# Performance work log

Hardware: AMD Instinct MI355X
Metric: run time of the kernel (lower is better)

Reference implementation:

```python
import math
import jax, jax.numpy as jnp
from jax import lax
import numpy as np

D_MODEL = 1024
BATCH = 4
SEQ = 4096
DEPTH = 1
DEC_BATCH = 32
DEC_SEQ = 4
PAST_LEN = 8192
PAGE_SIZE = 128

HEAD_DIM = 64
NSA_HEADS = 8
NSA_KV_HEADS = 2
NSA_GROUP = NSA_HEADS // NSA_KV_HEADS
CMP_LEN = 32
CMP_STRIDE = 16
CMP_RATIO = CMP_LEN // CMP_STRIDE
CMP_HIDDEN = 64
SLC_BLOCK = 64
SLC_RATIO = SLC_BLOCK // CMP_STRIDE
N_SELECT = 16
WINDOW = 512
Q_BLOCK = 128
N_KV_SLOTS = 6
GLA_HEADS = 4
GLA_DK = 64
GLA_DV = 128
GLA_LOWRANK = 16
GLA_NORMALIZER = 16.0
GLA_CHUNK = 32
N_BUCKETS = 32
MAX_DISTANCE = 128
D_FF = ((8 * D_MODEL + 767) // 768) * 256
D_PLE = 256
EPS = 1e-6
NEG_INF = -1e30
FORCED_SCORE = 1e9

NSA_Q_DIM = NSA_HEADS * HEAD_DIM
NSA_KV_DIM = N_KV_SLOTS * NSA_KV_HEADS * HEAD_DIM
NSA_GATE_DIM = 3 * NSA_HEADS
GLA_QK_DIM = GLA_HEADS * GLA_DK
GLA_V_DIM = GLA_HEADS * GLA_DV
MIX_WIDTH = NSA_Q_DIM + GLA_V_DIM
IN_SPLITS = (NSA_Q_DIM, NSA_KV_DIM, NSA_GATE_DIM, GLA_QK_DIM, GLA_QK_DIM, GLA_V_DIM, GLA_LOWRANK, GLA_V_DIM)
IN_DIM = sum(IN_SPLITS)


def rmsnorm(x, g):
    xf = x.astype(jnp.float32)
    xf = xf * lax.rsqrt(jnp.mean(xf * xf, axis=-1, keepdims=True) + EPS)
    return xf.astype(x.dtype) * g


def t5_bucket(dist):
    n = jnp.maximum(dist, 0)
    max_exact = N_BUCKETS // 2
    nf = jnp.maximum(n, 1).astype(jnp.float32)
    large = max_exact + (jnp.log(nf / max_exact) / math.log(MAX_DISTANCE / max_exact)
                         * (N_BUCKETS - max_exact)).astype(jnp.int32)
    large = jnp.minimum(large, N_BUCKETS - 1)
    return jnp.where(n < max_exact, n, large)


def split_projection(xn, w_in):
    B, T, _ = xn.shape
    offs = np.cumsum(IN_SPLITS)[:-1].tolist()
    q_n, kv, gt, q_g, k_g, v_g, lr, g_g = jnp.split(xn @ w_in, offs, axis=-1)
    q_n = q_n.reshape(B, T, NSA_KV_HEADS, NSA_GROUP, HEAD_DIM)
    kv = kv.reshape(B, T, N_KV_SLOTS, NSA_KV_HEADS, HEAD_DIM)
    gt = jax.nn.sigmoid(gt).reshape(B, T, 3, NSA_KV_HEADS, NSA_GROUP, 1)
    q_g = q_g.reshape(B, T, GLA_HEADS, GLA_DK) * (GLA_DK ** -0.5)
    k_g = k_g.reshape(B, T, GLA_HEADS, GLA_DK)
    v_g = v_g.reshape(B, T, GLA_HEADS, GLA_DV)
    g_g = g_g.reshape(B, T, GLA_HEADS, GLA_DV)
    return q_n, kv, gt, q_g, k_g, v_g, lr, g_g


def compress_rows(rows, pe, w1, w2):
    B, T, G, HD = rows.shape
    nb = T // CMP_STRIDE
    sub = rows[:, :nb * CMP_STRIDE].reshape(B, nb, CMP_STRIDE, G, HD)
    pe_r = pe.reshape(CMP_RATIO, CMP_STRIDE, HD)
    w1_r = w1.reshape(CMP_RATIO, CMP_STRIDE, HD, CMP_HIDDEN)
    n_cmp = nb - CMP_RATIO + 1
    h = sum(jnp.einsum('bnsgd,sdh->bngh', sub[:, j:j + n_cmp] + pe_r[j][:, None, :], w1_r[j])
            for j in range(CMP_RATIO))
    return jnp.einsum('bngh,hd->bngd', jax.nn.gelu(h), w2)


def nsa_query_block(q, pos, k_cmp, v_cmp, k_slc, v_slc, rel_bias):
    B, Q, G, R, _ = q.shape
    scale = HEAD_DIM ** -0.5
    n_cmp = k_cmp.shape[1]
    n_slc = k_slc.shape[2]
    blk_end = jnp.arange(n_cmp, dtype=jnp.int32) * CMP_STRIDE + (CMP_LEN - 1)
    dist_c = pos[:, None] - blk_end[None, :]
    vis_c = (dist_c >= 0)[None, :, :, None, None]
    bias_c = rel_bias[t5_bucket(dist_c)].reshape(Q, n_cmp, G, R)
    s_c = jnp.einsum('bqgrd,bngd->bqngr', q, k_cmp).astype(jnp.float32) * scale + bias_c
    p_c = jax.nn.softmax(jnp.where(vis_c, s_c, NEG_INF), axis=2) * vis_c
    o_cmp = jnp.einsum('bqngr,bngd->bqgrd', p_c.astype(v_cmp.dtype), v_cmp)
    imp = jnp.swapaxes(p_c.sum(-1), 2, 3)
    lead = CMP_RATIO - 1
    total = SLC_RATIO * n_slc + lead
    imp = jnp.pad(imp, ((0, 0), (0, 0), (0, 0), (lead, total - lead - n_cmp)))
    span = SLC_RATIO * (n_slc - 1) + 1
    imp_slc = sum(imp[..., m - n + lead: m - n + lead + span: SLC_RATIO]
                  for m in range(SLC_RATIO) for n in range(CMP_RATIO))
    blk = jnp.arange(n_slc, dtype=jnp.int32)[None, :]
    cur = (pos // SLC_BLOCK)[:, None]
    vis_s = blk * SLC_BLOCK <= pos[:, None]
    forced = (blk == 0) | (blk == cur) | (blk == cur - 1)
    score = jnp.where(forced[None, :, None], FORCED_SCORE,
                      jnp.where(vis_s[None, :, None], imp_slc, -1.0))
    n_sel = min(N_SELECT, n_slc)
    _, idx = lax.top_k(score, n_sel)
    b_idx = jnp.arange(B)[:, None, None, None]
    g_idx = jnp.arange(G)[None, None, :, None]
    n_keys = n_sel * SLC_BLOCK
    ks = k_slc[b_idx, g_idx, idx].reshape(B, Q, G, n_keys, HEAD_DIM)
    vs = v_slc[b_idx, g_idx, idx].reshape(B, Q, G, n_keys, HEAD_DIM)
    key_pos = (idx[..., None] * SLC_BLOCK + jnp.arange(SLC_BLOCK, dtype=jnp.int32)).reshape(B, Q, G, n_keys)
    dist_s = pos[None, :, None, None] - key_pos
    table_g = rel_bias.reshape(N_BUCKETS, G, R).transpose(1, 0, 2)
    bias_s = table_g[g_idx, t5_bucket(dist_s)]
    s_s = jnp.einsum('bqgrd,bqgkd->bqgkr', q, ks).astype(jnp.float32) * scale + bias_s
    p_s = jax.nn.softmax(jnp.where((dist_s >= 0)[..., None], s_s, NEG_INF), axis=3)
    o_slc = jnp.einsum('bqgkr,bqgkd->bqgrd', p_s.astype(vs.dtype), vs)
    return o_cmp, o_slc


def nsa_global(q, pos, rows, cmp_pe, cmp_w1, cmp_w2, rel_bias, q_block):
    B, T = rows.shape[:2]
    k_cmp = compress_rows(rows[:, :, 0], cmp_pe[0], cmp_w1[0], cmp_w2[0])
    v_cmp = compress_rows(rows[:, :, 1], cmp_pe[1], cmp_w1[1], cmp_w2[1])
    n_slc = -(-T // SLC_BLOCK)
    slc = jnp.pad(rows[:, :, 2:4], ((0, 0), (0, n_slc * SLC_BLOCK - T), (0, 0), (0, 0), (0, 0)))
    slc = slc.reshape(B, n_slc, SLC_BLOCK, 2, NSA_KV_HEADS, HEAD_DIM).transpose(3, 0, 4, 1, 2, 5)
    Q = q.shape[1]
    nqb = Q // q_block
    qb = jnp.swapaxes(q.reshape(B, nqb, q_block, NSA_KV_HEADS, NSA_GROUP, HEAD_DIM), 0, 1)
    pb = pos.reshape(nqb, q_block)
    o_cmp, o_slc = lax.map(
        lambda a: nsa_query_block(a[0], a[1], k_cmp, v_cmp, slc[0], slc[1], rel_bias), (qb, pb))
    o_cmp = jnp.swapaxes(o_cmp, 0, 1).reshape(B, Q, NSA_KV_HEADS, NSA_GROUP, HEAD_DIM)
    o_slc = jnp.swapaxes(o_slc, 0, 1).reshape(B, Q, NSA_KV_HEADS, NSA_GROUP, HEAD_DIM)
    return o_cmp, o_slc


def window_attend(q, k, v, q_pos, k_pos, rel_bias):
    B, N, Q, G, R, _ = q.shape
    K = k.shape[2]
    dist = q_pos[:, :, None] - k_pos[:, None, :]
    valid = ((dist >= 0) & (dist < WINDOW) & (k_pos[:, None, :] >= 0))[None, :, :, :, None, None]
    bias = rel_bias[t5_bucket(dist)].reshape(N, Q, K, G, R)
    s = jnp.einsum('bnqgrd,bnkgd->bnqkgr', q, k).astype(jnp.float32) * (HEAD_DIM ** -0.5) + bias
    p = jax.nn.softmax(jnp.where(valid, s, NEG_INF), axis=3)
    return jnp.einsum('bnqkgr,bnkgd->bnqgrd', p.astype(v.dtype), v)


def gla_chunked(q, k, v, log_a, s0):
    B, T, H, _ = q.shape
    DV = v.shape[-1]
    C = min(GLA_CHUNK, T)
    nc = -(-T // C)
    pad = nc * C - T

    def blocks(a):
        a = jnp.pad(a.astype(jnp.float32), ((0, 0), (0, pad), (0, 0), (0, 0)))
        return jnp.swapaxes(a.reshape(B, nc, C, H, a.shape[-1]), 0, 1)

    causal = jnp.tril(jnp.ones((C, C), dtype=bool))

    def step(S, blk):
        qc, kc, vc, ac = blk
        b = jnp.cumsum(ac, axis=1)
        qe = qc * jnp.exp(b)
        ke = kc * jnp.exp(-b)
        att = jnp.where(causal, jnp.einsum('bihd,bjhd->bhij', qe, ke), 0.0)
        o = jnp.einsum('bhij,bjhv->bihv', att, vc) + jnp.einsum('bihd,bhdv->bihv', qe, S)
        b_last = b[:, -1]
        kd = kc * jnp.exp(b_last[:, None] - b)
        S = S * jnp.exp(b_last)[..., None] + jnp.einsum('bjhd,bjhv->bhdv', kd, vc)
        return S, o

    S, o = lax.scan(step, s0.astype(jnp.float32), (blocks(q), blocks(k), blocks(v), blocks(log_a)))
    o = jnp.swapaxes(o, 0, 1).reshape(B, nc * C, H, DV)[:, :T]
    return o, S


def gla_branch(q_g, k_g, v_g, lr, w_gk, b_gk, s0):
    B, T = q_g.shape[:2]
    log_a = jax.nn.log_sigmoid((lr @ w_gk + b_gk).astype(jnp.float32)) / GLA_NORMALIZER
    o, S = gla_chunked(q_g, k_g, v_g, log_a.reshape(B, T, GLA_HEADS, GLA_DK), s0)
    return o.astype(q_g.dtype), S


def mixer_output(o_cmp, o_slc, o_win, gates, o_gla, g_gla, gla_norm, w_o):
    B, T = o_cmp.shape[:2]
    o_nsa = (gates[:, :, 0] * o_cmp + gates[:, :, 1] * o_slc + gates[:, :, 2] * o_win).reshape(B, T, NSA_Q_DIM)
    o_g = (rmsnorm(o_gla, gla_norm) * jax.nn.silu(g_gla)).reshape(B, T, GLA_V_DIM)
    return jnp.concatenate([o_nsa, o_g], axis=-1) @ w_o


def mix_prompt(xn, w_in, cmp_pe, cmp_w1, cmp_w2, w_gk, b_gk, gla_norm, w_o, rel_bias):
    B, T, _ = xn.shape
    q_n, kv, gates, q_g, k_g, v_g, lr, g_g = split_projection(xn, w_in)
    pos = jnp.arange(T, dtype=jnp.int32)
    o_cmp, o_slc = nsa_global(q_n, pos, kv[:, :, :4], cmp_pe, cmp_w1, cmp_w2, rel_bias, min(Q_BLOCK, T))
    nb = T // Q_BLOCK
    nwb = WINDOW // Q_BLOCK
    wk = jnp.pad(kv[:, :, 4:], ((0, 0), (nwb * Q_BLOCK, 0), (0, 0), (0, 0), (0, 0)))
    wk = wk.reshape(B, nb + nwb, Q_BLOCK, 2, NSA_KV_HEADS, HEAD_DIM)
    band = jnp.concatenate([wk[:, j:j + nb] for j in range(nwb + 1)], axis=2)
    k_pos = (jnp.arange(nb, dtype=jnp.int32)[:, None] - nwb) * Q_BLOCK + jnp.arange((nwb + 1) * Q_BLOCK, dtype=jnp.int32)[None, :]
    o_win = window_attend(q_n.reshape(B, nb, Q_BLOCK, NSA_KV_HEADS, NSA_GROUP, HEAD_DIM),
                          band[:, :, :, 0], band[:, :, :, 1], pos.reshape(nb, Q_BLOCK), k_pos, rel_bias)
    o_win = o_win.reshape(B, T, NSA_KV_HEADS, NSA_GROUP, HEAD_DIM)
    s0 = jnp.zeros((B, GLA_HEADS, GLA_DK, GLA_DV), jnp.float32)
    o_gla, s_new = gla_branch(q_g, k_g, v_g, lr, w_gk, b_gk, s0)
    out = mixer_output(o_cmp, o_slc, o_win, gates, o_gla, g_g, gla_norm, w_o)
# ... rest of the reference not shown
```

## Files before the change

kernel.hip:

```cpp
#include <hip/hip_runtime.h>
#include <cstdio>
#include <cstdint>

constexpr int DM = 1024, TP = 16384, TS = 128, MTOT = TP + TS, MPAD = 16640, SEQ = 4096, NBATCH = 4, DBATCH = 32, DSEQ = 4, PAST = 8192;
constexpr int NPROJ = 3072, DFF = 2816, DPLE = 256, NGU = 2 * DFF;
constexpr int C_QN = 0, C_KV = 512, C_WIN = 1024, C_GT = 1280, C_QG = 1304, C_KG = 1560, C_VG = 1816, C_LR = 2328, C_GG = 2344, NIN = 2856;
constexpr float EPS = 1e-6f;
constexpr size_t O_Y = 0, O_KV = (size_t)MTOT * 1024, O_WINP = O_KV + (size_t)MTOT * 512, O_WINS = O_WINP + 4 * 512 * 256,
                 O_GLAP = O_WINS + (size_t)32 * 512 * 256, O_GLAS = O_GLAP + 4 * 4 * 64 * 128, O_END = O_GLAS + (size_t)32 * 4 * 64 * 128;
namespace pg8 {
#define PG8_LAS __attribute__((address_space(3)))
typedef unsigned short bf16_t;
typedef short bf16x8 __attribute__((ext_vector_type(8)));
typedef float f32x4 __attribute__((ext_vector_type(4)));
typedef unsigned u32x4 __attribute__((ext_vector_type(4)));
constexpr int BM = 256, BK = 64, HALF = 128, HTB = HALF * BK * 2  , STAGE_BYTES = 8 * HTB, NXCD = 8, WGM = 8;

__host__ __device__ __forceinline__ int lds_byte(int r, int c) { const int st = (r >> 4) * 2 + (c >> 5), rr = r & 15, cc = c & 31, ob = rr * 64 + cc * 2; return st * 1024 + (ob ^ (((ob >> 9) & 1) << 5)); }
__host__ __device__ __forceinline__ void stage_rc(int b, int& R, int& C) { const int st = b / 1024, sb = b % 1024, swz = sb ^ (((sb >> 9) & 1) << 5); R = (st >> 1) * 16 + swz / 64; C = (st & 1) * 32 + (swz % 64) / 2; }
__host__ __device__ __forceinline__ int perm32(int rho) { const int n = rho >> 4, i = rho & 15; return 8 * (i >> 2) + 4 * n + (i & 3); }

struct Unit { int pm, pn; };
struct Gemm { const bf16_t* A; const bf16_t* Bt; int M, N, K; };

// ... 383 lines not shown
            __builtin_amdgcn_fence(__ATOMIC_ACQUIRE, "agent");
            xb_add(&bar[XB_XGEN(b.x)], 1u);
            asm volatile("s_waitcnt vmcnt(0)" ::: "memory");
        } else {
            XB_SPIN(xb_ld(&bar[XB_XGEN(b.x)]) == gen, bar);
            __builtin_amdgcn_fence(__ATOMIC_ACQUIRE, "agent");
            asm volatile("s_waitcnt vmcnt(0)" ::: "memory");
        }
    }
    __syncthreads();
}

struct Args { const float* in[26]; float* out; unsigned char* ws; int ph_lo, ph_hi; };
struct Frame {
    LAS unsigned char* lds;
    int tid, lane, wave, vcu, G;
};
__device__ __forceinline__ int hw_lane() { int l; asm volatile("v_mbcnt_lo_u32_b32 %0, -1, 0\n\tv_mbcnt_hi_u32_b32 %0, -1, %0" : "=v"(l)); return l; }
__device__ __forceinline__ int opaque(int x) { asm volatile("" : "+v"(x)); return x; }
__device__ __forceinline__ float wave_sum(float v) {
#pragma unroll
    for (int o = 1; o < 64; o <<= 1) v += __shfl_xor(v, o);
    return v;
}
__device__ __forceinline__ void p0_tr_item(const float* W, int ldw, int K, int nsrc, int nblk, bf16* WT, int mode, const float* kscale, LAS float* scr, int item, int lane) {
    const int kb = item / nblk, nb = item % nblk, k0 = 64 * kb, n0 = 32 * nb;
    const int nn = n0 + (lane & 31);
#pragma unroll 8
    for (int i = 0; i < 32; ++i) { const int kk = 2 * i + (lane >> 5); float v = 0.f; if (nn < nsrc) { v = W[(size_t)(k0 + kk) * ldw + nn]; if (kscale) v *= kscale[k0 + kk]; } scr[kk * 33 + (lane & 31)] = v; }
    LDS_WAIT(); asm volatile("" ::: "memory");
    const int c = lane & 7;
#pragma unroll
    for (int j = 0; j < 4; ++j) { const int n = (lane >> 3) + 8 * j; const LAS float* s = scr + (8 * c) * 33 + n;
        v4u o; o.x = pk2(s[0 * 33], s[1 * 33]); o.y = pk2(s[2 * 33], s[3 * 33]); o.z = pk2(s[4 * 33], s[5 * 33]); o.w = pk2(s[6 * 33], s[7 * 33]);
        const int ng = n0 + n; const int drow = (mode == 0) ? ng : (256 * (ng >> 7) + (ng & 127) + (mode == 2 ? 128 : 0));
        *(GAS v4u*)(WT + (size_t)drow * K + k0 + 8 * c) = o; }
    LDS_WAIT(); asm volatile("" ::: "memory");
}
__device__ __forceinline__ void rms_row_to_bf16(const float* xrow, const float* g, bf16* orow, int lane) {
    const GAS f32x4* xr = (const GAS f32x4*)xrow + lane; const GAS f32x4* gr = (const GAS f32x4*)g + lane;
    f32x4 v[4]; float s = 0.f;
#pragma unroll
    for (int j = 0; j < 4; ++j) { v[j] = xr[64 * j]; s += (v[j].x * v[j].x + v[j].y * v[j].y) + (v[j].z * v[j].z + v[j].w * v[j].w); }
    const float rstd = 1.0f / sqrtf(wave_sum(s) * (1.f / DM) + EPS);
    GAS unsigned long long* o8 = (GAS unsigned long long*)orow + lane;
#pragma unroll
    for (int j = 0; j < 4; ++j) { const f32x4 gg = gr[64 * j];
        o8[64 * j] = (unsigned long long)pk2(v[j].x * rstd * gg.x, v[j].y * rstd * gg.y) | ((unsigned long long)pk2(v[j].z * rstd * gg.z, v[j].w * rstd * gg.w) << 32); }
}
__device__ __forceinline__ void p0_prologue(const Frame& F, const Args& A) {
    unsigned char* ws = A.ws;
    LAS float* scr = (LAS float*)(F.lds + F.wave * 16384);
    const int gw = F.vcu * NWAVES + F.wave, NGW = F.G * NWAVES, lane = F.lane;
    constexpr int I_IN = 16 * 96, I_O = 16 * 32, I_G = 16 * 88, I_D = 44 * 32, I_PG = 16 * 32, I_PL = 4 * 32, I_C1 = 2 * 32 * 2, I_C2 = 2 * 1 * 2;
    constexpr int NITEMS = I_IN + I_O + 2 * I_G + I_D + I_PG + I_PL + I_C1 + I_C2;
    for (int it = gw; it < NITEMS; it += NGW) {
        int r = it;
        if (r < I_IN) { p0_tr_item(A.in[9], NIN, 1024, NIN, 96, (bf16*)(ws + WS_WIN), 0, nullptr, scr, r, lane); continue; } r -= I_IN;
        if (r < I_O) { p0_tr_item(A.in[16], 1024, 1024, 1024, 32, (bf16*)(ws + WS_WO), 0, nullptr, scr, r, lane); continue; } r -= I_O;
        if (r < I_G) { p0_tr_item(A.in[18], DFF, 1024, DFF, 88, (bf16*)(ws + WS_WGU), 1, A.in[17], scr, r, lane); continue; } r -= I_G;
        if (r < I_G) { p0_tr_item(A.in[19], DFF, 1024, DFF, 88, (bf16*)(ws + WS_WGU), 2, A.in[17], scr, r, lane); continue; } r -= I_G;
        if (r < I_D) { p0_tr_item(A.in[20], 1024, DFF, 1024, 32, (bf16*)(ws + WS_WDN), 0, nullptr, scr, r, lane); continue; } r -= I_D;
        if (r < I_PG) { p0_tr_item(A.in[23], 1024, 1024, 1024, 32, (bf16*)(ws + WS_WPG), 0, A.in[22], scr, r, lane); continue; } r -= I_PG;
        if (r < I_PL) { p0_tr_item(A.in[21], 1024, 256, 1024, 32, (bf16*)(ws + WS_WPLE), 0, nullptr, scr, r, lane); continue; } r -= I_PL;
        if (r < I_C1) { const int slot = r / 64; p0_tr_item(A.in[11] + (size_t)slot * 2048 * 64, 64, 2048, 64, 2, (bf16*)(ws + WS_WC1) + (size_t)slot * 64 * 2048, 0, nullptr, scr, r % 64, lane); continue; } r -= I_C1;
        { const int slot = r / 2; p0_tr_item(A.in[12] + (size_t)slot * 64 * 64, 64, 64, 64, 2, (bf16*)(ws + WS_WC2) + (size_t)slot * 64 * 64, 0, nullptr, scr, r % 2, lane); }
    }
    if (F.vcu < 2) { const int slot = F.vcu; const float* pe = A.in[10] + slot * 2048 + F.wave * 256; const float* w1 = A.in[11] + (size_t)slot * 2048 * 64 + (size_t)F.wave * 256 * 64; float a = 0.f;
#pragma unroll 16
        for (int k = 0; k < 256; ++k) a += pe[k] * w1[k * 64 + lane];
        ((LAS float*)(F.lds + F.wave * 16384 + 12288))[lane] = a; __syncthreads();
        if (F.wave == 0) { float t = 0.f;
#pragma unroll
            for (int w = 0; w < 8; ++w) t += ((LAS float*)(F.lds + w * 16384 + 12288))[lane];
            ((float*)(ws + WS_C1))[slot * 64 + lane] = t; }
    }
    bf16* XN = (bf16*)(ws + WS_XN);
    for (int m = gw; m < MPAD; m += NGW) {
        if (m < MTOT) { const float* xr = (m < TP) ? A.in[0] + (size_t)m * DM : A.in[1] + (size_t)(m - TP) * DM; rms_row_to_bf16(xr, A.in[8], XN + (size_t)m * DM, lane); }
        else { GAS v4u* o = (GAS v4u*)(XN + (size_t)m * DM) + lane; o[0] = (v4u){0, 0, 0, 0}; o[64] = (v4u){0, 0, 0, 0}; }
    }
    bf16* PP = (bf16*)(ws + WS_PPLE);
    for (int m = gw; m < MPAD; m += NGW) {
        v2u o = (v2u){0, 0};
        if (m < MTOT) { const float* pr = (m < TP) ? A.in[6] + (size_t)m * DPLE : A.in[7] + (size_t)(m - TP) * DPLE; const f32x4 v = ((const GAS f32x4*)pr)[lane]; o.x = pk2(v.x, v.y); o.y = pk2(v.z, v.w); }
        ((GAS v2u*)(PP + (size_t)m * DPLE))[lane] = o;
        if (m >= MTOT) { GAS v4u* z = (GAS v4u*)((bf16*)(ws + WS_MIX) + (size_t)m * DM) + lane; z[0] = (v4u){0, 0, 0, 0}; z[64] = (v4u){0, 0, 0, 0}; }
    }
    for (int it = gw; it < DBATCH * 508; it += NGW) { const int b = it / 508, r = it % 508;
        ((GAS f32x4*)(A.out + O_WINS + (size_t)(b * 512 + r) * 256))[lane] = ((const GAS f32x4*)(A.in[3] + (size_t)(b * 512 + r + 4) * 256))[lane]; }
}

constexpr float LOG2E = 1.4426950408889634f;
typedef short v4i16_t __attribute__((ext_vector_type(4)));
__device__ __forceinline__ s16x4 vtr(LAS const unsigned char* p) { return __builtin_bit_cast(s16x4, __builtin_amdgcn_ds_read_tr16_b64_v4i16((LAS v4i16_t*)p)); }
__device__ __forceinline__ unsigned cvtpk(float lo, float hi) { typedef float f2 __attribute__((ext_vector_type(2))); typedef __bf16 b2 __attribute__((ext_vector_type(2))); f2 v = {lo, hi}; b2 b = __builtin_convertvector(v, b2); return __builtin_bit_cast(unsigned, b); }
__device__ __forceinline__ int t5_bucket(int n) {
    if (n < 16) return n;
    const int large = 16 + (int)(logf((float)n / 16.0f) / 2.0794415416798357f * 16.0f);
    return large < 31 ? large : 31;
}
constexpr int HI_BASE = 131072 + 512, AT_LUT = HI_BASE, HI_IMPA = AT_LUT + 4096, HI_IMPB = HI_IMPA + 2176, HI_SEL = HI_IMPB + 2176, HI_SCS = HI_SEL + 128, HI_TL = HI_SCS + 512, HI_XCH = HI_TL + 512, HI_END = HI_XCH + 8192;
constexpr int AT_K0 = 0, AT_V0 = 16384, AT_IMPA = 36864, AT_IMPB = AT_IMPA + 64 * 65 * 4 + 64, AT_SEL = AT_IMPB + 64 * 65 * 4 + 64, AT_MISC = AT_SEL + 1024, AT_QF = ((AT_MISC + 4096 + 1023) / 1024) * 1024, AT_END = AT_QF + 32768;
struct AttnLane {
    int koff;
    int kx;
    int voff0, voff1;
    int r32, h;
};
__device__ __forceinline__ AttnLane attn_lane(int lane) {
    AttnLane L; L.r32 = lane & 31; L.h = lane >> 5; L.koff = L.r32 * 128; L.kx = (L.r32 >> 1) & 7;
    const int i16 = lane & 15, q = i16 >> 2, p = i16 & 3, g1 = (lane >> 4) & 1;
    const int base = (4 * L.h + q) * 128 + g1 * 32 + (p >> 1) * 16 + (p & 1) * 8;
    L.voff0 = base + ((q >> 1) * 64); L.voff1 = base + (((q >> 1) ^ 1) * 64);
    return L;
}
__device__ __forceinline__ void attn_fill_lut(LAS float* lut, const float* rel_bias, int tid) {
    for (int e = tid; e < 1024; e += NWAVES * 64) { const int dist = e >> 3, hd = e & 7; lut[e] = rel_bias[t5_bucket(dist) * 8 + hd] * LOG2E; }
// ... 349 lines not shown
#pragma unroll
    for (int r = 0; r < 16; ++r) { oc[0][r] *= g0; oc[1][r] *= g0; }
#pragma unroll 1
    for (int br = 0; br < 2; ++br) {
        const int nt = br == 0 ? nsel : 9;
        float m = -INFINITY, l = 0.f; f32x16 o[2]; o[0] = f32x16{}; o[1] = f32x16{};
#pragma unroll 1
        for (int it = w; it < nt; it += 8) {
            const int j = br == 0 ? tlist[1 + it] : it;
            samp_stage_tile(A, 1 + br, j, b, g, lane, kb, vb);
            f32x16 t0 = attn_qk(kb, 0, L, qf), t1 = attn_qk(kb, 1, L, qf);
            if (br == 0) {
                const bool selj = colok && (j >= 128 ? true : (j < 64 ? ((mylo >> j) & 1ull) : ((myhi >> (j - 64)) & 1ull)));
                if (j <= 125) score_far(t0, t1, selj ? bfar : -INFINITY);
                else score_near(t0, t1, L.h, lut, hd, pos - 64 * j, 1, 1 << 30, 64, selj);
            } else score_near(t0, t1, L.h, lut, hd, pos - (PAST - 512 + 64 * j), 1, 512, 516 - 64 * j, colok);
            attn_softmax_pv(vb, L, t0, t1, m, l, o);
        }
        l = xsum32(l);
        xch[(w * 64 + lane) * 4 + 2] = m; xch[(w * 64 + lane) * 4 + 3] = l;
        __syncthreads();
        float M = -INFINITY;
#pragma unroll
        for (int ww = 0; ww < 8; ++ww) M = fmaxf(M, xch[(ww * 64 + lane) * 4 + 2]);
        float Lt = 0.f;
#pragma unroll
        for (int ww = 0; ww < 8; ++ww) { const float mw = xch[(ww * 64 + lane) * 4 + 2]; Lt += (mw == -INFINITY) ? 0.f : xch[(ww * 64 + lane) * 4 + 3] * __builtin_amdgcn_exp2f(mw - M); }
        const float sc = (m == -INFINITY || !(Lt > 0.f)) ? 0.f : (br == 0 ? g1 : g2) * __builtin_amdgcn_exp2f(m - M) / Lt;
#pragma unroll
        for (int r = 0; r < 16; ++r) { oc[0][r] += sc * o[0][r]; oc[1][r] += sc * o[1][r]; }
        __syncthreads();
    }
    { LAS float* part = (LAS float*)kb;
#pragma unroll
      for (int r = 0; r < 16; ++r) { part[r * 64 + lane] = oc[0][r]; part[(16 + r) * 64 + lane] = oc[1][r]; } }
    __syncthreads();
    if (w == 0 && colok) {
        float res[32];
#pragma unroll
        for (int r = 0; r < 32; ++r) { float a = 0.f;
#pragma unroll
            for (int ww = 0; ww < 8; ++ww) a += ((LAS const float*)(sh + ww * 16384))[r * 64 + lane];
            res[r] = a; }
        bf16* dst = (bf16*)(A.ws + WS_MIX) + tokq * 1024 + hd * 64;
#pragma unroll
        for (int dt = 0; dt < 2; ++dt)
#pragma unroll
            for (int rq = 0; rq < 4; ++rq) { const int d0 = 32 * dt + 8 * rq + 4 * L.h;
                v2u ov; ov.x = cvtpk(res[16 * dt + 4 * rq], res[16 * dt + 4 * rq + 1]); ov.y = cvtpk(res[16 * dt + 4 * rq + 2], res[16 * dt + 4 * rq + 3]); *(v2u*)(dst + d0) = ov; }
    }
}

__device__ __forceinline__ float gelu_tanh(float x) { const float u = 0.7978845608028654f * (x + 0.044715f * x * x * x); const float t = 1.0f - 2.0f / (1.0f + __expf(2.0f * u)); return 0.5f * x * (1.0f + t); }
template <bool SAMPLE>
__device__ __forceinline__ void cmp_job(const Args& A, int b, int slot, int g, int grp, int lane) {
    const int r32 = lane & 31, h = lane >> 5;
    const int nsb = SAMPLE ? 512 : 256;
    int sb = 31 * grp + r32; const bool sbok = sb < nsb; if (!sbok) sb = nsb - 1;
    const bf16* W1 = (const bf16*)(A.ws + WS_WC1) + (size_t)slot * 64 * 2048;
    const bf16* PROJ = (const bf16*)(A.ws + WS_PROJ);
    f32x16 acc[2][2];
#pragma unroll
    for (int j = 0; j < 2; ++j) { acc[j][0] = f32x16{}; acc[j][1] = f32x16{}; }
    const bf16* w1p = W1 + (size_t)r32 * 2048 + 8 * h;
    const float* crow = nullptr; const bf16* prow = nullptr;
    if (SAMPLE) { const int p0 = 16 * sb; const int page = ((const int*)A.in[5])[b * 64 + (p0 >> 7)];
        crow = A.in[2] + ((size_t)(page * 128 + (p0 & 127)) * 4 + slot) * 128 + g * 64 + 8 * h; }
    else prow = PROJ + (size_t)(b * SEQ + 16 * sb) * NPROJ + C_KV + slot * 128 + g * 64 + 8 * h;
#pragma unroll 2
    for (int s = 0; s < 16; ++s) {
#pragma unroll
        for (int dq = 0; dq < 4; ++dq) {
            bf16x8 bf;
            if (SAMPLE) bf = __builtin_bit_cast(bf16x8, pack_f32x8(crow + (size_t)s * 512 + dq * 16));
            else bf = *(const bf16x8*)(prow + (size_t)s * NPROJ + dq * 16);
#pragma unroll
            for (int j = 0; j < 2; ++j)
#pragma unroll
                for (int ht = 0; ht < 2; ++ht) { const bf16x8 af = *(const bf16x8*)(w1p + (size_t)ht * 32 * 2048 + j * 1024 + s * 64 + dq * 16);
                    acc[j][ht] = __builtin_amdgcn_mfma_f32_32x32x16_bf16(af, bf, acc[j][ht], 0, 0, 0); }
        }
    }
    const float* c1p = (const float*)(A.ws + WS_C1) + slot * 64;
    bf16x8 xb[2][2];
#pragma unroll
    for (int ht = 0; ht < 2; ++ht) {
        float xv[16];
#pragma unroll
        for (int r = 0; r < 16; ++r) { const int hid = 32 * ht + (r & 3) + 8 * (r >> 2) + 4 * h;
            const float c1 = c1p[hid];
            const float h1 = __shfl(acc[1][ht][r], (lane & 32) | ((r32 + 1) & 31));
            xv[r] = gelu_tanh(acc[0][ht][r] + h1 + c1); }
#pragma unroll
        for (int s = 0; s < 2; ++s) { v4u pw; pw.x = cvtpk(xv[8 * s], xv[8 * s + 1]); pw.y = cvtpk(xv[8 * s + 2], xv[8 * s + 3]); pw.z = cvtpk(xv[8 * s + 4], xv[8 * s + 5]); pw.w = cvtpk(xv[8 * s + 6], xv[8 * s + 7]); xb[ht][s] = __builtin_bit_cast(bf16x8, pw); }
    }
    const bf16* W2 = (const bf16*)(A.ws + WS_WC2) + (size_t)slot * 64 * 64;
    f32x16 oo[2];
#pragma unroll
    for (int dt = 0; dt < 2; ++dt) {
        oo[dt] = f32x16{};
#pragma unroll
        for (int ht = 0; ht < 2; ++ht)
#pragma unroll
            for (int s = 0; s < 2; ++s) { const bf16* wp = W2 + (size_t)(32 * dt + r32) * 64 + 32 * ht + 16 * s + 4 * h;
                const v2u lo = *(const v2u*)wp, hi = *(const v2u*)(wp + 8); const v4u af = {lo.x, lo.y, hi.x, hi.y};
                oo[dt] = __builtin_amdgcn_mfma_f32_32x32x16_bf16(__builtin_bit_cast(bf16x8, af), xb[ht][s], oo[dt], 0, 0, 0); }
    }
    const int nblk = SAMPLE ? 511 : 255;
    if (r32 < 31 && sb < nblk && sbok) {
        bf16* dst = (bf16*)(A.ws + (SAMPLE ? (slot ? WS_VCS : WS_KCS) : (slot ? WS_VCP : WS_KCP))) + ((size_t)(b * nsb + sb) * 2 + g) * 64;
#pragma unroll
        for (int dt = 0; dt < 2; ++dt)
#pragma unroll
            for (int rq = 0; rq < 4; ++rq) { v2u wv; wv.x = cvtpk(oo[dt][4 * rq], oo[dt][4 * rq + 1]); wv.y = cvtpk(oo[dt][4 * rq + 2], oo[dt][4 * rq + 3]); *(v2u*)(dst + 32 * dt + 8 * rq + 4 * h) = wv; }
    }
}

__device__ __forceinline__ float log_sigmoid(float x) { return fminf(x, 0.f) - __logf(1.0f + __expf(-fabsf(x))); }
constexpr int G_QE = 0, G_KE = 8192, G_KDT = 16384, G_V = 24576, G_ST = 40960, G_LR = 73728, G_SEG = 77824, G_DEC = 79872, G_END = 80128;
__device__ __forceinline__ int sw128(int row, int ch) { return row * 128 + ((ch ^ ((row >> 1) & 7)) << 4); }

__device__ __forceinline__ void gla_local(const Frame& F, const Args& A, LAS unsigned char* sh, int unit) {
    const int b = unit >> 6, hh = (unit >> 4) & 3, sc = unit & 15;
    const int lane = opaque(F.lane), w = F.wave, tid = w * 64 + lane, r32 = lane & 31, h = lane >> 5;
    const bf16* PROJ = (const bf16*)(A.ws + WS_PROJ);
    const size_t tok0 = (size_t)b * SEQ + 256 * sc;
    const int c = lane;
    float wg[16];
#pragma unroll
    for (int r = 0; r < 16; ++r) wg[r] = A.in[13][r * 256 + hh * 64 + c];
    const float bg = A.in[14][hh * 64 + c];
    float Bprev = 0.f;
    const int dvt = w >> 1, it = w & 1;
    f32x16 accS = {};
    const int i16 = lane & 15, tq = i16 >> 2, tp = i16 & 3, g1 = (lane >> 4) & 1;
    const int vcol = ((4 * (dvt ^ tq) + 2 * g1 + (tp >> 1)) << 4) + (tp & 1) * 8;
    __syncthreads();
#pragma unroll 1
    for (int n = 0; n < 4; ++n) {
        const size_t tb = tok0 + 64 * n;
        { const int trow = tid >> 3, pr = tid & 7; const unsigned lw = *(const unsigned*)(PROJ + (tb + trow) * NPROJ + C_LR + 2 * pr);
          LAS float* lr = (LAS float*)(sh + G_LR); lr[trow * 16 + 2 * pr] = bflo(lw); lr[trow * 16 + 2 * pr + 1] = bfhi(lw);
#pragma unroll
          for (int k2 = 0; k2 < 2; ++k2) { const int ch = pr * 2 + k2; const v4u vv = *(const v4u*)(PROJ + (tb + trow) * NPROJ + C_VG + hh * 128 + ch * 8);
              *(LAS v4u*)(sh + G_V + trow * 256 + ((ch ^ ((trow & 3) << 2)) << 4)) = vv; } }
        __syncthreads();
        float cum[8], qv[8], kv[8];
        { LAS const float* lr = (LAS const float*)(sh + G_LR); float run = 0.f;
#pragma unroll
          for (int k = 0; k < 8; ++k) { const int i = 8 * w + k; float x = bg;
#pragma unroll
              for (int r = 0; r < 16; ++r) x += lr[i * 16 + r] * wg[r];
              run += log_sigmoid(x) * (1.0f / 16.0f); cum[k] = run;
              qv[k] = 0.125f * bf2f(PROJ[(tb + i) * NPROJ + C_QG + hh * 64 + c]); kv[k] = bf2f(PROJ[(tb + i) * NPROJ + C_KG + hh * 64 + c]); }
          ((LAS float*)(sh + G_SEG))[w * 64 + c] = run; }
        __syncthreads();
        { LAS const float* seg = (LAS const float*)(sh + G_SEG); float pre = 0.f, tot = 0.f;
#pragma unroll
          for (int g_ = 0; g_ < 8; ++g_) { const float sv = seg[g_ * 64 + c]; tot += sv; if (g_ < w) pre += sv; }
          const float eB = __expf(Bprev);
          unsigned kdw[4];
#pragma unroll
          for (int k = 0; k < 8; ++k) { const int i = 8 * w + k; const float bb = pre + cum[k];
              const float qe = qv[k] * __expf(bb), ke = kv[k] * __expf(-bb), kd = kv[k] * __expf(tot - bb);
              *(LAS unsigned short*)(sh + G_QE + sw128(i, c >> 3) + (c & 7) * 2) = (unsigned short)f2bf(qe);
              *(LAS unsigned short*)(sh + G_KE + sw128(i, c >> 3) + (c & 7) * 2) = (unsigned short)f2bf(ke);
              ((bf16*)(A.ws + WS_QB))[(tb + i) * 256 + hh * 64 + c] = (bf16)f2bf(qe * eB);
// ... 107 lines not shown
#pragma unroll
        for (int rq = 0; rq < 4; ++rq) { const int dv0 = 32 * t + 8 * rq + 4 * h; const f32x4 gnv = *(const f32x4*)(gn + dv0); const v2u gw = *(const v2u*)(gg + dv0);
            const float gv[4] = {bflo(gw.x), bfhi(gw.x), bflo(gw.y), bfhi(gw.y)}; float y[4];
#pragma unroll
            for (int e = 0; e < 4; ++e) y[e] = acc[t][4 * rq + e] * rstd * gnv[e] * gv[e] / (1.0f + __expf(-gv[e]));
            v2u ov; ov.x = cvtpk(y[0], y[1]); ov.y = cvtpk(y[2], y[3]); *(v2u*)(dst + dv0) = ov; }
}

__device__ __forceinline__ void gla_sample(const Frame& F, const Args& A, LAS unsigned char* sh, int unit) {
    const int b = unit >> 2, hh = unit & 3, tid = F.wave * 64 + opaque(F.lane);
    const bf16* PROJ = (const bf16*)(A.ws + WS_PROJ);
    LAS float* la = (LAS float*)sh;
    LAS float* qs = la + 256;
    LAS float* ks = qs + 256;
    LAS float* op = ks + 256;
    LAS float* of = op + 2048;
    __syncthreads();
    if (tid < 256) { const int t = tid >> 6, c = tid & 63; const size_t tok = (size_t)TP + b * 4 + t; float x = A.in[14][hh * 64 + c];
#pragma unroll
        for (int r = 0; r < 16; ++r) x += bf2f(PROJ[tok * NPROJ + C_LR + r]) * A.in[13][r * 256 + hh * 64 + c];
        la[tid] = __expf(log_sigmoid(x) * (1.0f / 16.0f)); qs[tid] = 0.125f * bf2f(PROJ[tok * NPROJ + C_QG + hh * 64 + c]); ks[tid] = bf2f(PROJ[tok * NPROJ + C_KG + hh * 64 + c]); }
    __syncthreads();
    const int dv = tid & 127, cg = tid >> 7;
    const float* s0 = A.in[4] + (size_t)(b * 4 + hh) * 8192;
    float S[16];
#pragma unroll
    for (int k = 0; k < 16; ++k) S[k] = s0[(16 * cg + k) * 128 + dv];
#pragma unroll
    for (int t = 0; t < 4; ++t) { const float vv = bf2f(PROJ[((size_t)TP + b * 4 + t) * NPROJ + C_VG + hh * 128 + dv]); float o = 0.f;
#pragma unroll
        for (int k = 0; k < 16; ++k) { const int c = 16 * cg + k; S[k] = la[t * 64 + c] * S[k] + ks[t * 64 + c] * vv; o += qs[t * 64 + c] * S[k]; }
        op[(cg * 4 + t) * 128 + dv] = o; }
    float* so = A.out + O_GLAS + (size_t)(b * 4 + hh) * 8192;
#pragma unroll
    for (int k = 0; k < 16; ++k) so[(16 * cg + k) * 128 + dv] = S[k];
    __syncthreads();
    { const int t = tid >> 7; of[t * 128 + dv] = (op[(0 * 4 + t) * 128 + dv] + op[(1 * 4 + t) * 128 + dv]) + (op[(2 * 4 + t) * 128 + dv] + op[(3 * 4 + t) * 128 + dv]); }
    __syncthreads();
    { const int t = tid >> 7; float ss = 0.f;
      for (int k = 0; k < 128; ++k) { const float v = of[t * 128 + k]; ss += v * v; }
      const float rstd = 1.0f / sqrtf(ss * (1.0f / 128.0f) + EPS); const size_t tok = (size_t)TP + b * 4 + t;
      const float gv = bf2f(PROJ[tok * NPROJ + C_GG + hh * 128 + dv]);
      const float y = of[t * 128 + dv] * rstd * A.in[15][dv] * gv / (1.0f + __expf(-gv));
      ((bf16*)(A.ws + WS_MIX))[tok * 1024 + 512 + hh * 128 + dv] = (bf16)f2bf(y); }
}

#ifdef PROBE_PHASE
#define PREP(k) ((PROBE_PHASE) == (k) ? 2 : 1)
#else
#define PREP(k) 1
#endif
__device__ __forceinline__ void phase2(const Frame& F, const Args& A) {
    LAS unsigned char* sh = F.lds;
    _Pragma("unroll 1") for (int rep = 0; rep < PREP(21); ++rep) { const int gw = F.vcu * NWAVES + F.wave, NGW = F.G * NWAVES; constexpr int NJP = 4 * 2 * 2 * 9, NJS = 32 * 2 * 2 * 17;
      for (int job = gw; job < NJP + NJS; job += NGW) {
          if (job >= NJS) { const int j = job - NJS; const int grp = j % 9, g = (j / 9) & 1, slot = (j / 18) & 1, b = j / 36;
#ifndef SKIP_CMP
 cmp_job<false>(A, b, slot, g, grp, opaque(F.lane));
#endif
 }
          else { const int grp = job % 17, g = (job / 17) & 1, slot = (job / 34) & 1, b = job / 68;
#ifndef SKIP_CMP
 cmp_job<true>(A, b, slot, g, grp, opaque(F.lane));
#endif
 }
      } }
    #ifndef SKIP_GLAL
    _Pragma("unroll 1") for (int rep = 0; rep < PREP(22); ++rep) for (int u = F.vcu; u < 256; u += F.G) gla_local(F, A, sh, u);
#endif
    #ifndef SKIP_GLAS
    _Pragma("unroll 1") for (int rep = 0; rep < PREP(24); ++rep) for (int u = F.vcu; u < 128; u += F.G) gla_sample(F, A, sh, u);
#endif
    __syncthreads();
    attn_fill_lut((LAS float*)(sh + AT_LUT), A.in[24], F.tid);
    __syncthreads();
    _Pragma("unroll 1") for (int rep = 0; rep < PREP(23); ++rep) for (int p = F.vcu; p < 256; p += F.G) { const int bg = p >> 5, s = p & 31;
#ifndef SKIP_WIN
 win_unit(F, A, sh, bg >> 1, bg & 1, 63 - s); win_unit(F, A, sh, bg >> 1, bg & 1, s);
#endif
 }
}
__device__ __forceinline__ void phase3(const Frame& F, const Args& A) {
    LAS unsigned char* sh = F.lds;
    #ifndef SKIP_GLAO
    _Pragma("unroll 1") for (int rep = 0; rep < PREP(31); ++rep) for (int u = F.vcu; u < 256; u += F.G) gla_out(F, A, sh, u);
#endif
    __syncthreads();
    attn_fill_lut((LAS float*)(sh + AT_LUT), A.in[24], F.tid);
    __syncthreads();
    #ifndef SKIP_SAMP
    _Pragma("unroll 1") for (int rep = 0; rep < PREP(32); ++rep) for (int u = F.vcu; u < 64; u += F.G) samp_unit(F, A, sh, u >> 1, u & 1);
#endif
    _Pragma("unroll 1") for (int rep = 0; rep < PREP(33); ++rep) for (int p = F.vcu; p < 256; p += F.G) { const int bg = p >> 5, s = p & 31;
#ifndef SKIP_NSA
 nsa_unit(F, A, sh, bg >> 1, bg & 1, 63 - s); nsa_unit(F, A, sh, bg >> 1, bg & 1, s);
#endif
 }
}

template <class Epi>
__device__ __forceinline__ void skinny_phase(const Frame& F, const bf16* Act, int lda, const bf16* Bt, int K, int ncolgrp, const Epi& E) {
    const int lane = hw_lane(), w = F.wave, c16 = lane & 15, kg = lane >> 4;
    const int tg = w & 1, kq = w >> 1, kq_len = K / 4;
    LAS f32x4* xs = (LAS f32x4*)F.lds;
    for (int job = blockIdx.x; job < 4 * ncolgrp; job += F.G) {
        const int cg = job >> 2, tok = TP + 32 * (job & 3) + 16 * tg + c16;
        const bf16* ap = Bt + (size_t)(16 * cg + c16) * K + kq * kq_len + 8 * kg;
        const bf16* bp = Act + (size_t)tok * lda + kq * kq_len + 8 * kg;
        f32x4 acc = {0.f, 0.f, 0.f, 0.f};
#pragma unroll 8
        for (int ks = 0; ks < kq_len / 32; ++ks) { const bf16x8 af = *(const bf16x8*)(ap + 32 * ks), bf = *(const bf16x8*)(bp + 32 * ks); acc = __builtin_amdgcn_mfma_f32_16x16x32_bf16(af, bf, acc, 0, 0, 0); }
        __syncthreads();
        xs[w * 64 + lane] = acc;
        __syncthreads();
        if (kq == 0) { const f32x4 v = (xs[tg * 64 + lane] + xs[(2 + tg) * 64 + lane]) + (xs[(4 + tg) * 64 + lane] + xs[(6 + tg) * 64 + lane]); E(v, tok, 16 * cg + 4 * kg, kg); }
    }
}
struct SkInProj { bf16* proj; float* out;
    __device__ __forceinline__ void operator()(f32x4 v, int tok, int col, int kg) const {
// ... 134 lines not shown
```

Baseline: 1.385 ms.

## Restructure NSA compression MLP as workgroup-cooperative units with prefetch and LDS staging

```diff
diff --git a/kernel.hip b/kernel.hip
--- a/kernel.hip
+++ b/kernel.hip
@@ -459,7 +459,7 @@
     unsigned char* ws = A.ws;
     LAS float* scr = (LAS float*)(F.lds + F.wave * 16384);
     const int gw = F.vcu * NWAVES + F.wave, NGW = F.G * NWAVES, lane = F.lane;
-    constexpr int I_IN = 16 * 96, I_O = 16 * 32, I_G = 16 * 88, I_D = 44 * 32, I_PG = 16 * 32, I_PL = 4 * 32, I_C1 = 2 * 32 * 2, I_C2 = 2 * 1 * 2;
+    constexpr int I_IN = 16 * 96, I_O = 16 * 32, I_G = 16 * 88, I_D = 44 * 32, I_PG = 16 * 32, I_PL = 4 * 32, I_C1 = 128  , I_C2 = 2 * 1 * 2;
     constexpr int NITEMS = I_IN + I_O + 2 * I_G + I_D + I_PG + I_PL + I_C1 + I_C2;
     for (int it = gw; it < NITEMS; it += NGW) {
         int r = it;
@@ -470,7 +470,13 @@
         if (r < I_D) { p0_tr_item(A.in[20], 1024, DFF, 1024, 32, (bf16*)(ws + WS_WDN), 0, nullptr, scr, r, lane); continue; } r -= I_D;
         if (r < I_PG) { p0_tr_item(A.in[23], 1024, 1024, 1024, 32, (bf16*)(ws + WS_WPG), 0, A.in[22], scr, r, lane); continue; } r -= I_PG;
         if (r < I_PL) { p0_tr_item(A.in[21], 1024, 256, 1024, 32, (bf16*)(ws + WS_WPLE), 0, nullptr, scr, r, lane); continue; } r -= I_PL;
-        if (r < I_C1) { const int slot = r / 64; p0_tr_item(A.in[11] + (size_t)slot * 2048 * 64, 64, 2048, 64, 2, (bf16*)(ws + WS_WC1) + (size_t)slot * 64 * 2048, 0, nullptr, scr, r % 64, lane); continue; } r -= I_C1;
+        if (r < I_C1) {
+#pragma unroll
+            for (int q4 = 0; q4 < 4; ++q4) { const int ch = (r * 4 + q4) * 64 + lane; const int l = ch & 63, ks = (ch >> 6) & 63, ht = (ch >> 12) & 1, jj = (ch >> 13) & 1, slot = ch >> 14;
+                const float* src = A.in[11] + ((size_t)slot * 2048 + jj * 1024 + 16 * ks + 8 * (l >> 5)) * 64 + 32 * ht + (l & 31);
+                v4u o; o.x = pk2(src[0], src[64]); o.y = pk2(src[128], src[192]); o.z = pk2(src[256], src[320]); o.w = pk2(src[384], src[448]);
+                *(GAS v4u*)((bf16*)(ws + WS_WC1) + (size_t)ch * 8) = o; }
+            continue; } r -= I_C1;
         { const int slot = r / 2; p0_tr_item(A.in[12] + (size_t)slot * 64 * 64, 64, 64, 64, 2, (bf16*)(ws + WS_WC2) + (size_t)slot * 64 * 64, 0, nullptr, scr, r % 2, lane); }
     }
     if (F.vcu < 2) { const int slot = F.vcu; const float* pe = A.in[10] + slot * 2048 + F.wave * 256; const float* w1 = A.in[11] + (size_t)slot * 2048 * 64 + (size_t)F.wave * 256 * 64; float a = 0.f;
@@ -926,67 +932,96 @@
 }
 
 __device__ __forceinline__ float gelu_tanh(float x) { const float u = 0.7978845608028654f * (x + 0.044715f * x * x * x); const float t = 1.0f - 2.0f / (1.0f + __expf(2.0f * u)); return 0.5f * x * (1.0f + t); }
-template <bool SAMPLE>
-__device__ __forceinline__ void cmp_job(const Args& A, int b, int slot, int g, int grp, int lane) {
-    const int r32 = lane & 31, h = lane >> 5;
-    const int nsb = SAMPLE ? 512 : 256;
-    int sb = 31 * grp + r32; const bool sbok = sb < nsb; if (!sbok) sb = nsb - 1;
-    const bf16* W1 = (const bf16*)(A.ws + WS_WC1) + (size_t)slot * 64 * 2048;
-    const bf16* PROJ = (const bf16*)(A.ws + WS_PROJ);
-    f32x16 acc[2][2];
-#pragma unroll
-    for (int j = 0; j < 2; ++j) { acc[j][0] = f32x16{}; acc[j][1] = f32x16{}; }
-    const bf16* w1p = W1 + (size_t)r32 * 2048 + 8 * h;
-    const float* crow = nullptr; const bf16* prow = nullptr;
-    if (SAMPLE) { const int p0 = 16 * sb; const int page = ((const int*)A.in[5])[b * 64 + (p0 >> 7)];
-        crow = A.in[2] + ((size_t)(page * 128 + (p0 & 127)) * 4 + slot) * 128 + g * 64 + 8 * h; }
-    else prow = PROJ + (size_t)(b * SEQ + 16 * sb) * NPROJ + C_KV + slot * 128 + g * 64 + 8 * h;
-#pragma unroll 2
-    for (int s = 0; s < 16; ++s) {
-#pragma unroll
-        for (int dq = 0; dq < 4; ++dq) {
-            bf16x8 bf;
-            if (SAMPLE) bf = __builtin_bit_cast(bf16x8, pack_f32x8(crow + (size_t)s * 512 + dq * 16));
-            else bf = *(const bf16x8*)(prow + (size_t)s * NPROJ + dq * 16);
-#pragma unroll
-            for (int j = 0; j < 2; ++j)
-#pragma unroll
-                for (int ht = 0; ht < 2; ++ht) { const bf16x8 af = *(const bf16x8*)(w1p + (size_t)ht * 32 * 2048 + j * 1024 + s * 64 + dq * 16);
-                    acc[j][ht] = __builtin_amdgcn_mfma_f32_32x32x16_bf16(af, bf, acc[j][ht], 0, 0, 0); }
+constexpr int CM_X = 0, CM_SB = 2064  , CM_H = 32 * CM_SB + 1024, CM_HCOL = 272  , CM_HT = 32 * CM_HCOL, CM_END = CM_H + 4 * CM_HT;
+constexpr int NCU_P = 4 * 2 * 2 * 9, NCU_S = 32 * 2 * 2 * 17;
+__device__ __forceinline__ int cmp_decode(int u) { if (u < NCU_S) return (1 << 20) | ((u / 68) << 12) | (((u / 34) & 1) << 9) | (((u / 17) & 1) << 8) | (u % 17); const int j = u - NCU_S; return ((j / 36) << 12) | (((j / 18) & 1) << 9) | (((j / 9) & 1) << 8) | (j % 9); }
+#define CU_SAMPLE(c) ((c) >> 20)
+#define CU_B(c) (((c) >> 12) & 255)
+#define CU_SLOT(c) (((c) >> 9) & 1)
+#define CU_G(c) (((c) >> 8) & 1)
+#define CU_GRP(c) ((c) & 255)
+__device__ __forceinline__ void cmp_issue(const Args& A, const int c, int tid, v4u (&R)[16]) {
+    if (CU_SAMPLE(c)) {
+        const float* cache = A.in[2]; const int* pt = (const int*)A.in[5] + CU_B(c) * 64;
+#pragma unroll
+        for (int i = 0; i < 16; ++i) { const int q = tid + 512 * i, row = q >> 4, pc = q & 15; int p = 16 * 31 * CU_GRP(c) + row; p = p < PAST ? p : PAST - 1;
+            const int page = pt[p >> 7];
+            R[i] = *(const v4u*)(cache + ((size_t)(page * 128 + (p & 127)) * 4 + CU_SLOT(c)) * 128 + CU_G(c) * 64 + pc * 4); }
+    } else {
+        const bf16* PROJ = (const bf16*)(A.ws + WS_PROJ);
+#pragma unroll
+        for (int i = 0; i < 8; ++i) { const int q = tid + 512 * i, row = q >> 3, pc = q & 7; int p = 16 * 31 * CU_GRP(c) + row; p = p < SEQ ? p : SEQ - 1;
+            R[i] = *(const v4u*)(PROJ + ((size_t)CU_B(c) * SEQ + p) * NPROJ + C_KV + CU_SLOT(c) * 128 + CU_G(c) * 64 + pc * 8); }
+#pragma unroll
+        for (int i = 8; i < 16; ++i) R[i] = (v4u){0u, 0u, 0u, 0u};
+    }
+}
+__device__ __forceinline__ void cmp_commit(LAS unsigned char* sh, const int c, int tid, const v4u (&R)[16]) {
+    if (CU_SAMPLE(c)) {
+#pragma unroll
+        for (int i = 0; i < 16; ++i) { const int q = tid + 512 * i, row = q >> 4, pc = q & 15;
+            v2u w; w.x = pk2(__uint_as_float(R[i].x), __uint_as_float(R[i].y)); w.y = pk2(__uint_as_float(R[i].z), __uint_as_float(R[i].w));
+            *(LAS v2u*)(sh + CM_X + (row >> 4) * CM_SB + (row & 15) * 128 + pc * 8) = w; }
+    } else {
+#pragma unroll
+        for (int i = 0; i < 8; ++i) { const int q = tid + 512 * i, row = q >> 3, pc = q & 7; *(LAS v4u*)(sh + CM_X + (row >> 4) * CM_SB + (row & 15) * 128 + pc * 16) = R[i]; }
+    }
+}
+__device__ __forceinline__ void cmp_phase(const Frame& F, const Args& A, LAS unsigned char* sh) {
+    const int lane = opaque(F.lane), w = F.wave, tid = w * 64 + lane, r32 = lane & 31, h = lane >> 5;
+    const int j = w & 1, ht = (w >> 1) & 1, kh = w >> 2;
+    v4u R[16];
+    int u = F.vcu;
+    if (u >= NCU_S + NCU_P) return;
+    int cu = cmp_decode(u);
+    cmp_issue(A, cu, tid, R);
+    for (;;) {
+        __syncthreads();
+        cmp_commit(sh, cu, tid, R);
+        __syncthreads();
+        const int cur = cu;
+        const int un = u + F.G; const bool more = un < NCU_S + NCU_P;
+        cu = cmp_decode(more ? un : u); cmp_issue(A, cu, tid, R);
+        { const bf16* wf = (const bf16*)(A.ws + WS_WC1) + ((size_t)(((CU_SLOT(cur) * 2 + j) * 2 + ht) * 64 + 32 * kh) * 64 + lane) * 8;
+          LAS const unsigned char* xb = sh + CM_X + r32 * CM_SB + h * 16;
+          f32x16 acc = {};
+#pragma unroll 8
+          for (int k2 = 0; k2 < 32; ++k2) { const int ks = 32 * kh + k2; const bf16x8 af = *(const bf16x8*)(wf + (size_t)k2 * 512);
+              const bf16x8 bf = *(LAS const bf16x8*)(xb + (ks >> 2) * 128 + (ks & 3) * 32);
+              acc = __builtin_amdgcn_mfma_f32_32x32x16_bf16(af, bf, acc, 0, 0, 0); }
+          LAS unsigned char* hb = sh + CM_H + (j * 2 + kh) * CM_HT + r32 * CM_HCOL + (32 * ht + 4 * h) * 4;
+#pragma unroll
+          for (int rq = 0; rq < 4; ++rq) *(LAS f32x4*)(hb + 32 * rq) = (f32x4){acc[4 * rq], acc[4 * rq + 1], acc[4 * rq + 2], acc[4 * rq + 3]}; }
+        __syncthreads();
+        if (w < 2) {
+            const float* c1p = (const float*)(A.ws + WS_C1) + CU_SLOT(cur) * 64;
+            const bf16* W2 = (const bf16*)(A.ws + WS_WC2) + (size_t)CU_SLOT(cur) * 64 * 64;
+            const int i1 = r32 < 31 ? r32 + 1 : 31;
+            f32x16 oo = {};
+#pragma unroll
+            for (int ks = 0; ks < 4; ++ks) {
+                const int hid0 = 16 * ks + 8 * h; float xv[8];
+#pragma unroll
+                for (int e4 = 0; e4 < 2; ++e4) {
+                    const f32x4 a0 = *(LAS const f32x4*)(sh + CM_H + 0 * CM_HT + r32 * CM_HCOL + (hid0 + 4 * e4) * 4), a1 = *(LAS const f32x4*)(sh + CM_H + 1 * CM_HT + r32 * CM_HCOL + (hid0 + 4 * e4) * 4);
+                    const f32x4 b0 = *(LAS const f32x4*)(sh + CM_H + 2 * CM_HT + i1 * CM_HCOL + (hid0 + 4 * e4) * 4), b1 = *(LAS const f32x4*)(sh + CM_H + 3 * CM_HT + i1 * CM_HCOL + (hid0 + 4 * e4) * 4);
+                    const f32x4 cc = *(const f32x4*)(c1p + hid0 + 4 * e4);
+#pragma unroll
+                    for (int e = 0; e < 4; ++e) xv[4 * e4 + e] = gelu_tanh((a0[e] + a1[e]) + (b0[e] + b1[e]) + cc[e]);
+                }
+                v4u pw; pw.x = cvtpk(xv[0], xv[1]); pw.y = cvtpk(xv[2], xv[3]); pw.z = cvtpk(xv[4], xv[5]); pw.w = cvtpk(xv[6], xv[7]);
+                const bf16x8 af = *(const bf16x8*)(W2 + (size_t)(32 * w + r32) * 64 + hid0);
+                oo = __builtin_amdgcn_mfma_f32_32x32x16_bf16(af, __builtin_bit_cast(bf16x8, pw), oo, 0, 0, 0);
+            }
+            const int nsb = CU_SAMPLE(cur) ? 512 : 256, sb = 31 * CU_GRP(cur) + r32;
+            if (r32 < 31 && sb < nsb - 1) {
+                bf16* dst = (bf16*)(A.ws + (CU_SAMPLE(cur) ? (CU_SLOT(cur) ? WS_VCS : WS_KCS) : (CU_SLOT(cur) ? WS_VCP : WS_KCP))) + ((size_t)(CU_B(cur) * nsb + sb) * 2 + CU_G(cur)) * 64 + 32 * w + 4 * h;
+#pragma unroll
+                for (int rq = 0; rq < 4; ++rq) { v2u wv; wv.x = cvtpk(oo[4 * rq], oo[4 * rq + 1]); wv.y = cvtpk(oo[4 * rq + 2], oo[4 * rq + 3]); *(v2u*)(dst + 8 * rq) = wv; }
+            }
         }
-    }
-    const float* c1p = (const float*)(A.ws + WS_C1) + slot * 64;
-    bf16x8 xb[2][2];
-#pragma unroll
-    for (int ht = 0; ht < 2; ++ht) {
-        float xv[16];
-#pragma unroll
-        for (int r = 0; r < 16; ++r) { const int hid = 32 * ht + (r & 3) + 8 * (r >> 2) + 4 * h;
-            const float c1 = c1p[hid];
-            const float h1 = __shfl(acc[1][ht][r], (lane & 32) | ((r32 + 1) & 31));
-            xv[r] = gelu_tanh(acc[0][ht][r] + h1 + c1); }
-#pragma unroll
-        for (int s = 0; s < 2; ++s) { v4u pw; pw.x = cvtpk(xv[8 * s], xv[8 * s + 1]); pw.y = cvtpk(xv[8 * s + 2], xv[8 * s + 3]); pw.z = cvtpk(xv[8 * s + 4], xv[8 * s + 5]); pw.w = cvtpk(xv[8 * s + 6], xv[8 * s + 7]); xb[ht][s] = __builtin_bit_cast(bf16x8, pw); }
-    }
-    const bf16* W2 = (const bf16*)(A.ws + WS_WC2) + (size_t)slot * 64 * 64;
-    f32x16 oo[2];
-#pragma unroll
-    for (int dt = 0; dt < 2; ++dt) {
-        oo[dt] = f32x16{};
-#pragma unroll
-        for (int ht = 0; ht < 2; ++ht)
-#pragma unroll
-            for (int s = 0; s < 2; ++s) { const bf16* wp = W2 + (size_t)(32 * dt + r32) * 64 + 32 * ht + 16 * s + 4 * h;
-                const v2u lo = *(const v2u*)wp, hi = *(const v2u*)(wp + 8); const v4u af = {lo.x, lo.y, hi.x, hi.y};
-                oo[dt] = __builtin_amdgcn_mfma_f32_32x32x16_bf16(__builtin_bit_cast(bf16x8, af), xb[ht][s], oo[dt], 0, 0, 0); }
-    }
-    const int nblk = SAMPLE ? 511 : 255;
-    if (r32 < 31 && sb < nblk && sbok) {
-        bf16* dst = (bf16*)(A.ws + (SAMPLE ? (slot ? WS_VCS : WS_KCS) : (slot ? WS_VCP : WS_KCP))) + ((size_t)(b * nsb + sb) * 2 + g) * 64;
-#pragma unroll
-        for (int dt = 0; dt < 2; ++dt)
-#pragma unroll
-            for (int rq = 0; rq < 4; ++rq) { v2u wv; wv.x = cvtpk(oo[dt][4 * rq], oo[dt][4 * rq + 1]); wv.y = cvtpk(oo[dt][4 * rq + 2], oo[dt][4 * rq + 3]); *(v2u*)(dst + 32 * dt + 8 * rq + 4 * h) = wv; }
+        if (!more) break;
+        u = un;
     }
 }
 
@@ -1200,19 +1235,9 @@
 #endif
 __device__ __forceinline__ void phase2(const Frame& F, const Args& A) {
     LAS unsigned char* sh = F.lds;
-    _Pragma("unroll 1") for (int rep = 0; rep < PREP(21); ++rep) { const int gw = F.vcu * NWAVES + F.wave, NGW = F.G * NWAVES; constexpr int NJP = 4 * 2 * 2 * 9, NJS = 32 * 2 * 2 * 17;
-      for (int job = gw; job < NJP + NJS; job += NGW) {
-          if (job >= NJS) { const int j = job - NJS; const int grp = j % 9, g = (j / 9) & 1, slot = (j / 18) & 1, b = j / 36;
 #ifndef SKIP_CMP
- cmp_job<false>(A, b, slot, g, grp, opaque(F.lane));
+    _Pragma("unroll 1") for (int rep = 0; rep < PREP(21); ++rep) cmp_phase(F, A, sh);
 #endif
- }
-          else { const int grp = job % 17, g = (job / 17) & 1, slot = (job / 34) & 1, b = job / 68;
-#ifndef SKIP_CMP
- cmp_job<true>(A, b, slot, g, grp, opaque(F.lane));
-#endif
- }
-      } }
     #ifndef SKIP_GLAL
     _Pragma("unroll 1") for (int rep = 0; rep < PREP(22); ++rep) for (int u = F.vcu; u < 256; u += F.G) gla_local(F, A, sh, u);
 #endif
```

Result: faster. 1.305 ms (-5.8%).
